# Kernel optimization log

Measured on AMD Instinct MI355X. Metric: run time of the kernel, lower is better.

The kernel has to match this reference:

```python
import math
import jax, jax.numpy as jnp
from jax import lax


D_MODEL = 2048
BATCH = 2
SEQ = 4096
DEPTH = 4

N_MIXERS = 4
HEAD_DIM = 128
N_SB_HEADS = D_MODEL // HEAD_DIM
N_FOX_HEADS = D_MODEL // HEAD_DIM
SWA_HEAD_DIM = 64
N_SWA_HEADS = D_MODEL // SWA_HEAD_DIM
N_SWA_KV_HEADS = N_SWA_HEADS // 8
WINDOW = 128
MLA_HEADS = D_MODEL // 128
Q_LORA = D_MODEL // 4
KV_LORA = D_MODEL // 8
QK_NOPE = 128
QK_ROPE = 64
V_HEAD = 128
ROPE_THETA = 10000.0
MEM_LEN = 256
MEM_HEADS = 4
MEM_HEAD_DIM = 128
D_FF = ((8 * D_MODEL // 3 + 255) // 256) * 256
CONV_WIDTH = 3
NUM_BUCKETS = 32
MAX_DISTANCE = 128
Q_BLOCK = 128
EPS = 1e-6

SB_W = N_SB_HEADS * HEAD_DIM
FOX_W = N_FOX_HEADS * HEAD_DIM
SWA_W = N_SWA_HEADS * SWA_HEAD_DIM
SWA_KV_W = N_SWA_KV_HEADS * SWA_HEAD_DIM
MLA_W = MLA_HEADS * V_HEAD
MEM_W = MEM_HEADS * MEM_HEAD_DIM


def _n_uses(m):
    return (DEPTH - m + N_MIXERS - 1) // N_MIXERS


def _rmsnorm(x, g):
    x32 = x.astype(jnp.float32)
    y = x32 * lax.rsqrt(jnp.mean(x32 * x32, axis=-1, keepdims=True) + EPS)
    return y.astype(x.dtype) * g


def _to_blocks(a):
    B, H, S = a.shape[:3]
    a = a.reshape((B, H, S // Q_BLOCK, Q_BLOCK) + a.shape[3:])
    return jnp.moveaxis(a, 2, 0)


def _from_blocks(a):
    nb, B, H, qb = a.shape[:4]
    return jnp.moveaxis(a, 0, 2).reshape((B, H, nb * qb) + a.shape[4:])


def _stick_breaking_attention(q, k, v):
    S = q.shape[2]
    scale = q.shape[-1] ** -0.5
    kpos = jnp.arange(S)

    def block(xs):
        qb, i = xs
        qpos = i * Q_BLOCK + jnp.arange(Q_BLOCK)
        z = jnp.einsum('bhqd,bhkd->bhqk', qb, k).astype(jnp.float32) * scale
        strict = kpos[None, :] < qpos[:, None]
        log_keep = jnp.where(strict, jax.nn.log_sigmoid(-z), 0.0)
        log_after = lax.cumsum(log_keep, axis=3, reverse=True) - log_keep
        a = jnp.where(strict, jnp.exp(jax.nn.log_sigmoid(z) + log_after), 0.0)
        return jnp.einsum('bhqk,bhkd->bhqd', a.astype(v.dtype), v)

    out = lax.map(block, (_to_blocks(q), jnp.arange(S // Q_BLOCK)))
    return _from_blocks(out)


def _causal_softmax_attention(q, k, v, log_fcum=None):
    S = q.shape[2]
    scale = q.shape[-1] ** -0.5
    kpos = jnp.arange(S)
    nb = S // Q_BLOCK

    def block(xs):
        qb, i = xs[0], xs[1]
        qpos = i * Q_BLOCK + jnp.arange(Q_BLOCK)
        logits = jnp.einsum('bhqd,bhkd->bhqk', qb, k).astype(jnp.float32) * scale
        if log_fcum is not None:
            logits = logits + (xs[2][..., :, None] - log_fcum[:, :, None, :])
        logits = jnp.where(kpos[None, :] <= qpos[:, None], logits, -jnp.inf)
        p = jax.nn.softmax(logits, axis=-1)
        return jnp.einsum('bhqk,bhkd->bhqd', p.astype(v.dtype), v)

    if log_fcum is None:
        xs = (_to_blocks(q), jnp.arange(nb))
    else:
        xs = (_to_blocks(q), jnp.arange(nb), _to_blocks(log_fcum))
    return _from_blocks(lax.map(block, xs))


def _memory_attention(q_mem, mem_h, w_mem_kv):
    B, S, _ = q_mem.shape
    q = q_mem.reshape(B, S, MEM_HEADS, MEM_HEAD_DIM)
    kv = (mem_h @ w_mem_kv).reshape(B, mem_h.shape[1], 2, MEM_HEADS, MEM_HEAD_DIM)
    logits = jnp.einsum('bshd,bmhd->bhsm', q, kv[:, :, 0]).astype(jnp.float32) * MEM_HEAD_DIM ** -0.5
    p = jax.nn.softmax(logits, axis=-1)
    o = jnp.einsum('bhsm,bmhd->bshd', p.astype(q.dtype), kv[:, :, 1])
    return o.reshape(B, S, MEM_W)


def _heads(t, n, d):
    B, S, _ = t.shape
    return t.reshape(B, S, n, d).transpose(0, 2, 1, 3)


def _merge_heads(t):
    B, H, S, d = t.shape
    return t.transpose(0, 2, 1, 3).reshape(B, S, H * d)


def _sb_mixer(h, mem_h, w_in, w_mem_kv, w_out):
    q, k, v, q_mem = jnp.split(h @ w_in, [SB_W, 2 * SB_W, 3 * SB_W], axis=-1)
    o = _stick_breaking_attention(_heads(q, N_SB_HEADS, HEAD_DIM), _heads(k, N_SB_HEADS, HEAD_DIM),
                                  _heads(v, N_SB_HEADS, HEAD_DIM))
    o_mem = _memory_attention(q_mem, mem_h, w_mem_kv)
    return jnp.concatenate([_merge_heads(o), o_mem], axis=-1) @ w_out


def _fox_mixer(h, mem_h, w_in, b_f, w_mem_kv, w_out):
    q, k, v, f_logit, q_mem = jnp.split(
        h @ w_in, [FOX_W, 2 * FOX_W, 3 * FOX_W, 3 * FOX_W + N_FOX_HEADS], axis=-1)
    log_f = jax.nn.log_sigmoid((f_logit + b_f).astype(jnp.float32))
    log_fcum = jnp.cumsum(log_f, axis=1).transpose(0, 2, 1)
    o = _causal_softmax_attention(_heads(q, N_FOX_HEADS, HEAD_DIM), _heads(k, N_FOX_HEADS, HEAD_DIM),
                                  _heads(v, N_FOX_HEADS, HEAD_DIM), log_fcum)
    o_mem = _memory_attention(q_mem, mem_h, w_mem_kv)
    return jnp.concatenate([_merge_heads(o), o_mem], axis=-1) @ w_out


def _t5_bucket(dist):
    max_exact = NUM_BUCKETS // 2
    d = jnp.maximum(dist, 1).astype(jnp.float32)
    large = max_exact + (jnp.log(d / max_exact) / math.log(MAX_DISTANCE / max_exact)
                         * (NUM_BUCKETS - max_exact)).astype(jnp.int32)
    return jnp.where(dist < max_exact, dist, jnp.minimum(large, NUM_BUCKETS - 1))


def _swa_mixer(h, mem_h, rel_bias, w_in, sinks, w_mem_kv, w_out):
    B, S, _ = h.shape
    q, k, v, q_mem = jnp.split(h @ w_in, [SWA_W, SWA_W + SWA_KV_W, SWA_W + 2 * SWA_KV_W], axis=-1)
    nb = S // WINDOW
    G = N_SWA_HEADS // N_SWA_KV_HEADS
    qb = q.reshape(B, nb, WINDOW, N_SWA_KV_HEADS, G, SWA_HEAD_DIM)

    def window_keys(t):
        t = jnp.pad(t.reshape(B, S, N_SWA_KV_HEADS, SWA_HEAD_DIM), ((0, 0), (WINDOW, 0), (0, 0), (0, 0)))
        t = t.reshape(B, nb + 1, WINDOW, N_SWA_KV_HEADS, SWA_HEAD_DIM)
        return jnp.concatenate([t[:, :-1], t[:, 1:]], axis=2)

    kw, vw = window_keys(k), window_keys(v)
    logits = jnp.einsum('bnqhgd,bnkhd->bnhgqk', qb, kw).astype(jnp.float32) * SWA_HEAD_DIM ** -0.5
    qi = jnp.arange(WINDOW)[:, None]
    kj = jnp.arange(2 * WINDOW)[None, :]
    dist = WINDOW + qi - kj
    band = (dist >= 0) & (dist < WINDOW)
    real = (jnp.arange(nb)[:, None, None] * WINDOW + kj[None] - WINDOW) >= 0
    mask = band[None] & real
    bias = rel_bias[_t5_bucket(jnp.maximum(dist, 0))]
    bias = bias.transpose(2, 0, 1).reshape(N_SWA_KV_HEADS, G, WINDOW, 2 * WINDOW)
    logits = jnp.where(mask[None, :, None, None], logits + bias.astype(jnp.float32), -jnp.inf)
    sink = sinks.reshape(N_SWA_KV_HEADS, G)[None, None, :, :, None, None].astype(jnp.float32)
    m = jnp.maximum(jnp.max(logits, axis=-1, keepdims=True), sink)
    p = jnp.exp(logits - m)
    w = p / (jnp.sum(p, axis=-1, keepdims=True) + jnp.exp(sink - m))
    o = jnp.einsum('bnhgqk,bnkhd->bnqhgd', w.astype(vw.dtype), vw).reshape(B, S, SWA_W)
    o_mem = _memory_attention(q_mem, mem_h, w_mem_kv)
    return jnp.concatenate([o, o_mem], axis=-1) @ w_out


def _rope(x, positions):
    half = x.shape[-1] // 2
    inv_freq = ROPE_THETA ** (-jnp.arange(half, dtype=jnp.float32) / half)
    ang = positions.astype(jnp.float32)[:, :, None, None] * inv_freq
    cos, sin = jnp.cos(ang).astype(x.dtype), jnp.sin(ang).astype(x.dtype)
    x1, x2 = x[..., :half], x[..., half:]
    return jnp.concatenate([x1 * cos - x2 * sin, x2 * cos + x1 * sin], axis=-1)


def _mla_mixer(h, mem_h, positions, w_in, q_norm, w_uq, kv_norm, w_ukv, w_mem_kv, w_out):
    B, S, _ = h.shape
    c_q, c_kv, k_rope, q_mem = jnp.split(
        h @ w_in, [Q_LORA, Q_LORA + KV_LORA, Q_LORA + KV_LORA + QK_ROPE], axis=-1)
    q = (_rmsnorm(c_q, q_norm) @ w_uq).reshape(B, S, MLA_HEADS, QK_NOPE + QK_ROPE)
    kv = (_rmsnorm(c_kv, kv_norm) @ w_ukv).reshape(B, S, MLA_HEADS, QK_NOPE + V_HEAD)
    q_nope, q_pe = jnp.split(q, [QK_NOPE], axis=-1)
    k_nope, v = jnp.split(kv, [QK_NOPE], axis=-1)
    q_pe = _rope(q_pe, positions)
    k_pe = _rope(k_rope[:, :, None, :], positions)
    q = jnp.concatenate([q_nope, q_pe], axis=-1)
    k = jnp.concatenate([k_nope, jnp.broadcast_to(k_pe, (B, S, MLA_HEADS, QK_ROPE))], axis=-1)
    o = _causal_softmax_attention(q.transpose(0, 2, 1, 3), k.transpose(0, 2, 1, 3), v.transpose(0, 2, 1, 3))
    o_mem = _memory_attention(q_mem, mem_h, w_mem_kv)
    return jnp.concatenate([_merge_heads(o), o_mem], axis=-1) @ w_out


def _conv_ffn(h, w_up, conv_w, conv_b, w_down):
    S = h.shape[1]
    u = h @ w_up
    up = jnp.pad(u, ((0, 0), (CONV_WIDTH - 1, 0), (0, 0)))
    c = conv_b
    for tap in range(CONV_WIDTH):
        c = c + conv_w[tap] * up[:, tap:tap + S]
    gate, val = jnp.split(c, [D_FF], axis=-1)
    return (jax.nn.silu(gate) * val) @ w_down


def setup_inputs(seed: int = 0) -> dict:
    key = jax.random.key(seed)
    ks = iter(jax.random.split(key, 32))
    f32 = jnp.float32

    def w(shape, fan_in):
        return jax.random.normal(next(ks), shape, f32) * fan_in ** -0.5

    def gain(shape):
        return 1.0 + 0.05 * jax.random.normal(next(ks), shape, f32)

    na, nb, nc, nd = _n_uses(0), _n_uses(1), _n_uses(2), _n_uses(3)
    x = jax.random.normal(next(ks), (BATCH, SEQ, D_MODEL), f32)
    mem = jax.random.normal(next(ks), (BATCH, MEM_LEN, D_MODEL), f32)
    positions = (jax.random.randint(next(ks), (BATCH, 1), 0, 1024, dtype=jnp.int32)
                 + jnp.arange(SEQ, dtype=jnp.int32)[None, :])
    rel_bias = 0.5 * jax.random.normal(next(ks), (NUM_BUCKETS, N_SWA_HEADS), f32)
    attn_norm = gain((DEPTH, D_MODEL))
    mem_norm = gain((DEPTH, D_MODEL))
    w_mem_kv = w((DEPTH, D_MODEL, 2 * MEM_W), D_MODEL)
    ffn_norm = gain((DEPTH, D_MODEL))
    ffn_w_up = w((DEPTH, D_MODEL, 2 * D_FF), D_MODEL)
    ffn_conv_w = w((DEPTH, CONV_WIDTH, 2 * D_FF), CONV_WIDTH)
    ffn_conv_b = 0.02 * jax.random.normal(next(ks), (DEPTH, 2 * D_FF), f32)
    ffn_w_down = w((DEPTH, D_FF, D_MODEL), D_FF)
    final_norm = gain((D_MODEL,))
    sb_w_in = w((na, D_MODEL, 3 * SB_W + MEM_W), D_MODEL)
    sb_w_out = w((na, SB_W + MEM_W, D_MODEL), SB_W + MEM_W)
# ... rest of the reference not shown
```

## Files before the change

kernel.hip:

```cpp
#include <hip/hip_runtime.h>
#include <hip/hip_cooperative_groups.h>
#include <cstdio>
#include <cstdint>
namespace cg = cooperative_groups;

#ifndef N_LAUNCH_MODE
#define N_LAUNCH_MODE 1
#endif

#ifndef RESCALE_ALWAYS
#define RESCALE_ALWAYS 1
#endif
#ifndef PROBE_GEMM_REPS
#define PROBE_GEMM_REPS 1
#endif
#ifndef PROBE_SYNC_EXTRA
#define PROBE_SYNC_EXTRA 0
#endif
#ifndef PROBE_ATT_REPS
#define PROBE_ATT_REPS 1
#endif
#define LAS __attribute__((address_space(3)))
typedef unsigned short bf16_t;
typedef short bf16x8 __attribute__((ext_vector_type(8)));
// ... 184 lines not shown
            f32x4 pa[4], pb[4];
#pragma unroll
            for (int i = 0; i < 4; ++i) { const unsigned qo = (row0 + h * HALF + i * 16) * 32u + fq * 8u; pa[i] = *(const f32x4*)(ssq + qo); pb[i] = *(const f32x4*)(ssq + qo + 4u); }
#pragma unroll
            for (int i = 0; i < 4; ++i) { float t = ((pa[i][0] + pa[i][1]) + (pa[i][2] + pa[i][3])) + ((pb[i][0] + pb[i][1]) + (pb[i][2] + pb[i][3]));
                t += __shfl_xor(t, 16); t += __shfl_xor(t, 32); const float rsr = rsqrtf(t * (1.f / 2048.f) + 1e-6f);
#pragma unroll
                for (int bj = 0; bj < 2; ++bj)
#pragma unroll
                    for (int n = 0; n < 2; ++n) { const f32x4 v = acc[h][bj][i][n] * rsr; pk[h][bj][i][n].x = cvt_pk_bf16(v[0], v[1]); pk[h][bj][i][n].y = cvt_pk_bf16(v[2], v[3]); } }
            __builtin_amdgcn_sched_barrier(0);
        }
#pragma unroll
        for (int n = 0; n < 2; ++n) {
            __builtin_amdgcn_sched_barrier(0);
            const unsigned ch = ch0 + 4u * n;
            const f32x4 wg0 = *(const f32x4*)(cw + ch), wg1 = *(const f32x4*)(cw + (11264u + ch)), wg2 = *(const f32x4*)(cw + (22528u + ch)), bg = *(const f32x4*)(cb + ch);
            const f32x4 wv0 = *(const f32x4*)(cw + (5632u + ch)), wv1 = *(const f32x4*)(cw + (16896u + ch)), wv2 = *(const f32x4*)(cw + (28160u + ch)), bv = *(const f32x4*)(cb + (5632u + ch));
#pragma unroll
            for (int ai = 0; ai < 2; ++ai) {
                u32x2 gp = (u32x2){0u, 0u}, vp = gp;
#pragma unroll
                for (int m = 0; m < 4; ++m) {
                    const unsigned row = row0 + ai * HALF + m * 16;
                    const u32x2 gc = pk[ai][0][m][n], vc = pk[ai][1][m][n];
                    u32x2 g1, g2, v1, v2;
#pragma unroll
                    for (int q = 0; q < 2; ++q) {
                        const unsigned a1 = ror1(gc[q]), b1 = ror1(gp[q]), a2 = ror2(gc[q]), b2 = ror2(gp[q]);
                        const unsigned c1 = ror1(vc[q]), d1 = ror1(vp[q]), c2 = ror2(vc[q]), d2 = ror2(vp[q]);
                        g1[q] = fr >= 1 ? a1 : b1; g2[q] = fr >= 2 ? a2 : b2; v1[q] = fr >= 1 ? c1 : d1; v2[q] = fr >= 2 ? c2 : d2;
                    }
                    float o[4];
#pragma unroll
                    for (int j = 0; j < 4; ++j) {
                        const int q = j >> 1; const bool hi = j & 1;
                        const float g0f = hi ? bf_hi(gc[q]) : bf_lo(gc[q]), g1f = hi ? bf_hi(g1[q]) : bf_lo(g1[q]), g2f = hi ? bf_hi(g2[q]) : bf_lo(g2[q]);
                        const float v0f = hi ? bf_hi(vc[q]) : bf_lo(vc[q]), v1f = hi ? bf_hi(v1[q]) : bf_lo(v1[q]), v2f = hi ? bf_hi(v2[q]) : bf_lo(v2[q]);
                        const float cg = bg[j] + wg0[j] * g2f + wg1[j] * g1f + wg2[j] * g0f;
                        const float cv = bv[j] + wv0[j] * v2f + wv1[j] * v1f + wv2[j] * v0f;
                        o[j] = __fdividef(cg, 1.f + __expf(-cg)) * cv;
                    }
                    { u32x2 w; w.x = cvt_pk_bf16(o[0], o[1]); w.y = cvt_pk_bf16(o[2], o[3]); *(u32x2*)(G + (row * 5632u + ch)) = w; }
                    if ((m == 0 && fr < 2) || (m == 3 && fr >= 14)) {
                        const unsigned slot = (m == 0) ? (unsigned)fr : (unsigned)(fr - 12), uo = ((row >> 6) * 4u + slot) * 11264u + ch;
                        *(u32x2*)(US + uo) = gc; *(u32x2*)(US + (uo + 5632u)) = vc;
                    }
                    gp = gc; vp = vc;
                    __builtin_amdgcn_sched_barrier(0);
                }
            }
        }
    }
    template <int KIND> __device__ __forceinline__ void run(const f32x4 (&acc)[2][2][4][2], const Unit& u, int wr, int wc, int fr, int fq) const {
        const int row0 = u.pm * BM + wr * 64 + fr, col0 = u.pn * BM + wc * 32 + 8 * fq;
        if (KIND == 2) { ffn_gate(acc, u, wr, wc, fr, fq); return; }
        if (KIND == 0) {
            const int sm = u.which ? smode2 : smode, ld = u.which ? ldc2 : ldc; bf16_t* Oo = u.which ? O2 : O;
            LAS float* wsc = (LAS float*)(lds + 131072) + (wr * 4 + wc) * 64;
            if (sm == 2) {
                const int i = fq * 16 + fr, tok = u.pn * BM + wc * 32 + (i & 31) + (i >> 5) * HALF;
                float t = 0.f;
#pragma unroll
                for (int j = 0; j < 8; ++j) { const f32x4 a = *(const f32x4*)(ssq + (size_t)tok * 32 + 4 * j); t += (a[0] + a[1]) + (a[2] + a[3]); }
                wsc[i] = rsqrtf(t * (1.f / 2048.f) + 1e-6f);
                asm volatile("s_waitcnt lgkmcnt(0)" ::: "memory");
            }
            float rs8[8];
            if (sm == 1) {
                f32x4 pa[8], pb[8];
#pragma unroll
                for (int i = 0; i < 8; ++i) { const float* q = ssq + (size_t)(row0 + (i >> 2) * HALF + (i & 3) * 16) * 32 + fq * 8; pa[i] = *(const f32x4*)q; pb[i] = *(const f32x4*)(q + 4); }
#pragma unroll
                for (int i = 0; i < 8; ++i) { float t = ((pa[i][0] + pa[i][1]) + (pa[i][2] + pa[i][3])) + ((pb[i][0] + pb[i][1]) + (pb[i][2] + pb[i][3]));
                    t += __shfl_xor(t, 16); t += __shfl_xor(t, 32); rs8[i] = rsqrtf(t * (1.f / 2048.f) + 1e-6f); }
            } else {
#pragma unroll
                for (int i = 0; i < 8; ++i) rs8[i] = 1.f;
            }
#pragma unroll
            for (int ai = 0; ai < 2; ++ai)
#pragma unroll
                for (int m = 0; m < 4; ++m) { const int row = row0 + ai * HALF + m * 16; bf16_t* rowp = Oo + (size_t)row * ld + col0;
                    const float rsr = rs8[ai * 4 + m];
#pragma unroll
                    for (int bj = 0; bj < 2; ++bj) { f32x4 v0 = acc[ai][bj][m][0] * rsr, v1 = acc[ai][bj][m][1] * rsr;
                        if (sm == 2) { const f32x4 q0 = *(const LAS f32x4*)(wsc + bj * 32 + 8 * fq), q1 = *(const LAS f32x4*)(wsc + bj * 32 + 8 * fq + 4); v0 = v0 * q0; v1 = v1 * q1; }
                        u32x4 w; w.x = cvt_pk_bf16(v0[0], v0[1]); w.y = cvt_pk_bf16(v0[2], v0[3]); w.z = cvt_pk_bf16(v1[0], v1[1]); w.w = cvt_pk_bf16(v1[2], v1[3]);
                        *(u32x4*)(rowp + bj * HALF) = w; } }
            if (sm == 2) asm volatile("s_waitcnt lgkmcnt(0)" ::: "memory");
        } else {
#pragma unroll
            for (int ai = 0; ai < 2; ++ai)
#pragma unroll
                for (int m = 0; m < 4; ++m) { const int row = row0 + ai * HALF + m * 16; float* rowp = X + (size_t)row * ldc + col0; bf16_t* bp = XB + (size_t)row * ldc + col0;
                    float ss = 0.f;
#pragma unroll
                    for (int bj = 0; bj < 2; ++bj) {
                        f32x4* p0 = (f32x4*)(rowp + bj * HALF); f32x4* p1 = (f32x4*)(rowp + bj * HALF + 4);
                        const f32x4 v0 = *p0 + acc[ai][bj][m][0], v1 = *p1 + acc[ai][bj][m][1];
                        *p0 = v0; *p1 = v1;
                        ss += (v0[0] * v0[0] + v0[1] * v0[1]) + (v0[2] * v0[2] + v0[3] * v0[3]) + (v1[0] * v1[0] + v1[1] * v1[1]) + (v1[2] * v1[2] + v1[3] * v1[3]);
                        u32x4 w; w.x = cvt_pk_bf16(v0[0], v0[1]); w.y = cvt_pk_bf16(v0[2], v0[3]); w.z = cvt_pk_bf16(v1[0], v1[1]); w.w = cvt_pk_bf16(v1[2], v1[3]);
                        *(u32x4*)(bp + bj * HALF) = w;
                    }
                    ss += __shfl_xor(ss, 16); ss += __shfl_xor(ss, 32);
                    if (fq == 0) ssq[(size_t)row * 32 + u.pn * 4 + wc] = ss;
                }
        }
    }
};

template <int KIND> __device__ __forceinline__ void gemm_phase(LAS unsigned char* lds, const Gemm g, const Order& S, const Epi& E) {
    const int tid = otid(), wid = __builtin_amdgcn_readfirstlane(tid >> 6), lane = tid & 63, wr = wid >> 2, wc = wid & 3, fr = lane & 15, fq = lane >> 4;
    const int K = g.K, nt = K / BK;
    unsigned voffA[2], voffB[2];
#pragma unroll
    for (int i = 0; i < 2; ++i) { int R, C; stage_rc(tid * 16 + i * 8192, R, C); const int Rb = (R & ~31) + perm32(R & 31);
        voffA[i] = (unsigned)(R * K + C) * 2u; voffB[i] = (unsigned)(Rb * K + C) * 2u; }
    const size_t kstep = (size_t)(BK * 2);
    const size_t hstep = (size_t)HALF * K * 2;
    const size_t tstep = 2 * hstep;
    const unsigned ldsw = (unsigned)wid * 1024u;
    const int aoff = lds_byte(wr * 64 + fr, fq * 8), boff = lds_byte(wc * 32 + fr, fq * 8);
#define PG8_SA(b, h) (((b) * 2 + (h)) * HTB)
#define PG8_SB(b, h) ((4 + (b) * 2 + (h)) * HTB)
#define PG8_STAGE(bufoff, gbase, voff) do { _Pragma("unroll") for (int _i = 0; _i < 2; ++_i) \
        __builtin_amdgcn_global_load_lds((const unsigned*)((const char*)(gbase) + (voff)[_i]), (LAS unsigned*)(lds + (bufoff) + ldsw + _i * 8192), 16, 0, 0); } while (0)
#define PG8_LDA(dst, b, h) do { _Pragma("unroll") for (int m = 0; m < 4; ++m) _Pragma("unroll") for (int k = 0; k < 2; ++k) dst[m][k] = *(const LAS bf16x8*)(lds + PG8_SA(b, h) + aoff + m * 2048 + k * 1024); } while (0)
#define PG8_LDB(dst, b, h) do { _Pragma("unroll") for (int n = 0; n < 2; ++n) _Pragma("unroll") for (int k = 0; k < 2; ++k) dst[n][k] = *(const LAS bf16x8*)(lds + PG8_SB(b, h) + boff + n * 2048 + k * 1024); } while (0)
#define PG8_MMA(ai, bj, At, Bt) do { __builtin_amdgcn_s_setprio(1); _Pragma("unroll") for (int m = 0; m < 4; ++m) _Pragma("unroll") for (int n = 0; n < 2; ++n) _Pragma("unroll") for (int k = 0; k < 2; ++k) \
        acc[ai][bj][m][n] = __builtin_amdgcn_mfma_f32_16x16x32_bf16(Bt[n][k], At[m][k], acc[ai][bj][m][n], 0, 0, 0); __builtin_amdgcn_s_setprio(0); } while (0)
#define PG8_WAIT_V(n) asm volatile("s_waitcnt vmcnt(" #n ")" ::: "memory")
#define PG8_WAIT_L(n) asm volatile("s_waitcnt lgkmcnt(" #n ")" ::: "memory")
#define PG8_BAR __builtin_amdgcn_s_barrier()
#define PG8_SCHED __builtin_amdgcn_sched_barrier(0)
    Unit cur, nxt; int ui = 0;
    if (!S.next(0, cur)) return;
    f32x4 acc[2][2][4][2];
#pragma unroll
    for (int a = 0; a < 2; ++a)
#pragma unroll
        for (int b = 0; b < 2; ++b)
#pragma unroll
            for (int m = 0; m < 4; ++m)
#pragma unroll
                for (int n = 0; n < 2; ++n) acc[a][b][m][n] = (f32x4){0.f, 0.f, 0.f, 0.f};
    bf16x8 At[4][2], B0[2][2], B1[2][2];
    const char* cA = (const char*)(cur.which ? g.A2 : g.A) + (size_t)cur.pm * tstep; const char* cB = (const char*)(cur.which ? g.Bt2 : g.Bt) + (size_t)cur.pn * tstep;
    PG8_STAGE(PG8_SB(0, 0), cB, voffB); PG8_STAGE(PG8_SA(0, 0), cA, voffA); PG8_STAGE(PG8_SB(0, 1), cB + hstep, voffB); PG8_STAGE(PG8_SA(0, 1), cA + hstep, voffA);
    if (wr == 1) PG8_BAR;
    PG8_WAIT_V(4); PG8_BAR;
    PG8_STAGE(PG8_SB(1, 0), cB + kstep, voffB); PG8_STAGE(PG8_SA(1, 0), cA + kstep, voffA); PG8_STAGE(PG8_SB(1, 1), cB + hstep + kstep, voffB);
    PG8_WAIT_V(6); PG8_BAR;
    for (;;) {
        const bool has_next = S.next(ui + 1, nxt);
        const char* nA = has_next ? (const char*)(nxt.which ? g.A2 : g.A) + (size_t)nxt.pm * tstep : cA; const char* nB = has_next ? (const char*)(nxt.which ? g.Bt2 : g.Bt) + (size_t)nxt.pn * tstep : cB;
        for (int t = 0; t < nt; t += 2) {
            const bool last = (t == nt - 2);
            const char* a1 = cA + (size_t)(t + 1) * kstep;
            const char* a2 = last ? nA : cA + (size_t)(t + 2) * kstep; const char* b2 = last ? nB : cB + (size_t)(t + 2) * kstep;
            const char* a3 = a2 + kstep; const char* b3 = b2 + kstep;
            PG8_LDB(B0, 0, 0); PG8_SCHED; PG8_LDA(At, 0, 0); PG8_STAGE(PG8_SA(1, 1), a1 + hstep, voffA);
            PG8_WAIT_L(8); PG8_BAR; PG8_WAIT_L(0); PG8_MMA(0, 0, At, B0); PG8_BAR; PG8_SCHED;
            PG8_LDB(B1, 0, 1); PG8_STAGE(PG8_SB(0, 0), b2, voffB);
            PG8_BAR; PG8_WAIT_L(0); PG8_MMA(0, 1, At, B1); PG8_BAR;
            PG8_LDA(At, 0, 1); PG8_STAGE(PG8_SA(0, 0), a2, voffA);
            PG8_BAR; PG8_WAIT_L(0); PG8_MMA(1, 0, At, B0); PG8_BAR; PG8_SCHED;
            PG8_STAGE(PG8_SB(0, 1), b2 + hstep, voffB);
            PG8_WAIT_V(6); PG8_BAR; PG8_MMA(1, 1, At, B1); PG8_BAR;
            PG8_LDB(B0, 1, 0); PG8_SCHED; PG8_LDA(At, 1, 0); PG8_STAGE(PG8_SA(0, 1), a2 + hstep, voffA);
            PG8_WAIT_L(8); PG8_BAR; PG8_WAIT_L(0); PG8_MMA(0, 0, At, B0); PG8_BAR; PG8_SCHED;
            PG8_LDB(B1, 1, 1); PG8_STAGE(PG8_SB(1, 0), b3, voffB);
            PG8_BAR; PG8_WAIT_L(0); PG8_MMA(0, 1, At, B1); PG8_BAR;
            PG8_LDA(At, 1, 1); PG8_STAGE(PG8_SA(1, 0), a3, voffA);
            PG8_BAR; PG8_WAIT_L(0); PG8_MMA(1, 0, At, B0); PG8_BAR; PG8_SCHED;
            PG8_STAGE(PG8_SB(1, 1), b3 + hstep, voffB);
            PG8_WAIT_V(6); PG8_BAR; PG8_MMA(1, 1, At, B1); PG8_BAR;
        }
        E.template run<KIND>(acc, cur, wr, wc, fr, fq);
        if (!has_next) break;
#pragma unroll
        for (int a = 0; a < 2; ++a)
#pragma unroll
            for (int b = 0; b < 2; ++b)
#pragma unroll
                for (int m = 0; m < 4; ++m)
#pragma unroll
                    for (int n = 0; n < 2; ++n) acc[a][b][m][n] = (f32x4){0.f, 0.f, 0.f, 0.f};
        cur = nxt; cA = nA; cB = nB; ++ui;
    }
    PG8_WAIT_V(0);
    if (wr == 0) PG8_BAR;
    PG8_BAR;
#undef PG8_SA
#undef PG8_SB
#undef PG8_STAGE
#undef PG8_LDA
#undef PG8_LDB
#undef PG8_MMA
#undef PG8_WAIT_V
#undef PG8_WAIT_L
#undef PG8_BAR
#undef PG8_SCHED
}
}

struct GemmDesc { const bf16_t* A; const bf16_t* Bt; int M, N, K; int kind; bf16_t* O; float* X; int ldc; int diag; int smode; };

struct Seg { const float* src; bf16_t* dst; const float* gain; int K, ldw, c0, ncols, rep, cstride, dstride, nitems; };
constexpr int NSEG = 37;

__device__ __forceinline__ void set_seg(LAS Seg* s, const float* src, bf16_t* dst, int K, int ldw, int c0, int ncols, int rep = 1, int cstride = 0, int dstride = 0, const float* gain = nullptr) {
    { int z = 0; asm volatile("" : "+v"(z)); K += z; ldw += z; c0 += z; ncols += z; rep += z; cstride += z; dstride += z; }
    { unsigned long long u0 = (unsigned long long)src, u1 = (unsigned long long)dst, u2 = (unsigned long long)gain; asm volatile("" : "+v"(u0), "+v"(u1), "+v"(u2));
      src = (const float*)u0; dst = (bf16_t*)u1; gain = (const float*)u2; }
    s->src = src; s->dst = dst; s->gain = gain; s->K = K; s->ldw = ldw; s->c0 = c0; s->ncols = ncols; s->rep = rep; s->cstride = cstride; s->dstride = dstride; s->nitems = (K / 64) * (ncols / 64) * rep;
}
__device__ void build_segs(const Params& p, LAS Seg* sg) {
    unsigned char* ws = p.ws; int n = 0;
    for (int i = 0; i < 4; ++i) {
        set_seg(sg + n++, p.in[I_WUP] + (size_t)i * 2048 * 11264, (bf16_t*)(ws + W_UP) + (size_t)i * 11264 * 2048, 2048, 11264, 0, 128, 44, 128, 256, p.in[I_FFN_NORM] + i * 2048);
        set_seg(sg + n++, p.in[I_WUP] + (size_t)i * 2048 * 11264, (bf16_t*)(ws + W_UP) + (size_t)i * 11264 * 2048 + (size_t)128 * 2048, 2048, 11264, 5632, 128, 44, 128, 256, p.in[I_FFN_NORM] + i * 2048);
        set_seg(sg + n++, p.in[I_WDOWN] + (size_t)i * 5632 * 2048, (bf16_t*)(ws + W_DOWN) + (size_t)i * 2048 * 5632, 5632, 2048, 0, 2048);
    }
    set_seg(sg + n++, p.in[I_SB_IN], (bf16_t*)(ws + W_SB_IN1), 2048, 6656, 0, 4096, 1, 0, 0, p.in[I_ATTN_NORM] + 0 * 2048);
    set_seg(sg + n++, p.in[I_SB_IN], (bf16_t*)(ws + W_SB_IN1) + (size_t)4096 * 2048, 2048, 6656, 6144, 512, 1, 0, 0, p.in[I_ATTN_NORM] + 0 * 2048);
    set_seg(sg + n++, p.in[I_SB_IN], (bf16_t*)(ws + W_SB_V), 2048, 6656, 4096, 2048, 1, 0, 0, p.in[I_ATTN_NORM] + 0 * 2048);
    set_seg(sg + n++, p.in[I_SB_OUT], (bf16_t*)(ws + W_SB_OUT), 2560, 2048, 0, 2048);
    set_seg(sg + n++, p.in[I_FOX_IN], (bf16_t*)(ws + W_FOX_IN1), 2048, 6672, 0, 4096, 1, 0, 0, p.in[I_ATTN_NORM] + 1 * 2048);
    set_seg(sg + n++, p.in[I_FOX_IN], (bf16_t*)(ws + W_FOX_IN1) + (size_t)4096 * 2048, 2048, 6672, 6160, 512, 1, 0, 0, p.in[I_ATTN_NORM] + 1 * 2048);
    set_seg(sg + n++, p.in[I_FOX_IN], (bf16_t*)(ws + W_FOX_V), 2048, 6672, 4096, 2048, 1, 0, 0, p.in[I_ATTN_NORM] + 1 * 2048);
    set_seg(sg + n++, p.in[I_FOX_OUT], (bf16_t*)(ws + W_FOX_OUT), 2560, 2048, 0, 2048);
    set_seg(sg + n++, p.in[I_SWA_IN], (bf16_t*)(ws + W_SWA_IN1), 2048, 3072, 0, 2304, 1, 0, 0, p.in[I_ATTN_NORM] + 2 * 2048);
    set_seg(sg + n++, p.in[I_SWA_IN], (bf16_t*)(ws + W_SWA_IN1) + (size_t)2304 * 2048, 2048, 3072, 2560, 512, 1, 0, 0, p.in[I_ATTN_NORM] + 2 * 2048);
    set_seg(sg + n++, p.in[I_SWA_IN], (bf16_t*)(ws + W_SWA_V), 2048, 3072, 2304, 256, 1, 0, 0, p.in[I_ATTN_NORM] + 2 * 2048);
    set_seg(sg + n++, p.in[I_SWA_OUT], (bf16_t*)(ws + W_SWA_OUT), 2560, 2048, 0, 2048);
    set_seg(sg + n++, p.in[I_MLA_IN], (bf16_t*)(ws + W_MLA_IN), 2048, 1344, 0, 1344, 1, 0, 0, p.in[I_ATTN_NORM] + 3 * 2048);
    set_seg(sg + n++, p.in[I_MLA_UQ], (bf16_t*)(ws + W_MLA_UQ), 512, 3072, 0, 3072);
    set_seg(sg + n++, p.in[I_MLA_UKV], (bf16_t*)(ws + W_MLA_KN), 256, 4096, 0, 128, 16, 256, 128);
    set_seg(sg + n++, p.in[I_MLA_UKV], (bf16_t*)(ws + W_MLA_V), 256, 4096, 128, 128, 16, 256, 128);
    set_seg(sg + n++, p.in[I_MLA_OUT], (bf16_t*)(ws + W_MLA_OUT), 2560, 2048, 0, 2048);
// ... 160 lines not shown
    const int gw = blockIdx.x * NWAVE + wave, NGW = gridDim.x * NWAVE;
    const bf16_t* pr = (const bf16_t*)(p.ws + OFF_PROJ);
    for (int row = gw; row < T; row += NGW) {
        const bf16_t* rp = pr + (size_t)row * 1536;
        { const u32x4 a = *(const u32x4*)(rp + lane * 8); float v[8];
#pragma unroll
          for (int e = 0; e < 4; ++e) { v[2 * e] = bf_lo(a[e]); v[2 * e + 1] = bf_hi(a[e]); }
          float ss = 0.f;
#pragma unroll
          for (int e = 0; e < 8; ++e) ss += v[e] * v[e];
          const float rs = rsqrtf(wave_sum(ss) * (1.f / 512.f) + 1e-6f);
          const f32x4 g0 = *(const f32x4*)(p.in[I_MLA_QN] + lane * 8), g1 = *(const f32x4*)(p.in[I_MLA_QN] + lane * 8 + 4);
          u32x4 w; w.x = cvt_pk_bf16(v[0] * rs * g0[0], v[1] * rs * g0[1]); w.y = cvt_pk_bf16(v[2] * rs * g0[2], v[3] * rs * g0[3]);
          w.z = cvt_pk_bf16(v[4] * rs * g1[0], v[5] * rs * g1[1]); w.w = cvt_pk_bf16(v[6] * rs * g1[2], v[7] * rs * g1[3]);
          *(u32x4*)((bf16_t*)(p.ws + OFF_CQN) + (size_t)row * 512 + lane * 8) = w; }
        { const u32x2 a = *(const u32x2*)(rp + 512 + lane * 4); float v[4] = {bf_lo(a.x), bf_hi(a.x), bf_lo(a.y), bf_hi(a.y)};
          const float ss = v[0] * v[0] + v[1] * v[1] + v[2] * v[2] + v[3] * v[3];
          const float rs = rsqrtf(wave_sum(ss) * (1.f / 256.f) + 1e-6f);
          const f32x4 g0 = *(const f32x4*)(p.in[I_MLA_KVN] + lane * 4);
          u32x2 w; w.x = cvt_pk_bf16(v[0] * rs * g0[0], v[1] * rs * g0[1]); w.y = cvt_pk_bf16(v[2] * rs * g0[2], v[3] * rs * g0[3]);
          *(u32x2*)((bf16_t*)(p.ws + OFF_CKVN) + (size_t)row * 256 + lane * 4) = w; }
        if (lane < 32) {
            const float x1 = __uint_as_float((unsigned)rp[768 + lane] << 16), x2 = __uint_as_float((unsigned)rp[800 + lane] << 16);
            const float pos = (float)((const int*)p.in[I_POS])[row]; float s, c; sincos_big(pos * rope_inv_freq(lane), s, c);
            bf16_t* ko = (bf16_t*)(p.ws + OFF_KPE) + (size_t)row * 64;
            const unsigned w = cvt_pk_bf16(x1 * c - x2 * s, x2 * c + x1 * s);
            ko[lane] = (bf16_t)(w & 0xffffu); ko[32 + lane] = (bf16_t)(w >> 16);
        }
    }
}

struct AttnArgs {
    const bf16_t* q; int ldq, qoff;
    const bf16_t* k; int ldk, koff;
    const bf16_t* k2;
    const bf16_t* vt; int ldvt, vrow0, vcol_base;
    int qrow_base, krow_base;
    bf16_t* o; int ocol;
    int q0;
    const float* lfc; const float* biasrow; float sink; const int* pos;
    float scale;
};

#ifndef NQB_SB
#define NQB_SB 2
#endif
#ifndef NQB_FOX
#define NQB_FOX 2
#endif
#ifndef NQB_SWA
#define NQB_SWA 2
#endif
#ifndef NQB_MLA
#define NQB_MLA 1
#endif
#ifndef NQB_MEM
#define NQB_MEM 1
#endif
template <int MODE, int NQB, int NNB, bool MASKED>
__device__ __forceinline__ void att_scores(f32x4 (&st)[4][NQB], f32x4 (&oacc)[NNB][NQB], float (&mrun)[NQB], float (&lsum)[NQB], float (&carry)[NQB], const float (&ct)[NQB],
                                           int wr0, int r, int quad, int kt, float scale2, LAS unsigned char* tbl) {
    const int key0 = kt * 64 + quad * 16;
#pragma unroll
    for (int qb = 0; qb < NQB; ++qb) {
        const int t = wr0 + qb * 16 + r;
        if (MODE == 0) {
            float pe = 1.f;
#pragma unroll
            for (int kb = 3; kb >= 0; --kb)
#pragma unroll
                for (int j = 3; j >= 0; --j) {
                    const float u = __builtin_amdgcn_fmed3f(st[kb][qb][j] * scale2, -115.f, 115.f);
                    const float e = fast_exp2(u);
                    float beta = __builtin_amdgcn_rcpf(1.f + e), omb = e * beta;
                    if (MASKED) { const bool valid = (key0 + kb * 4 + j) < t; beta = valid ? beta : 0.f; omb = valid ? omb : 1.f; }
                    st[kb][qb][j] = beta * pe;
                    pe *= omb;
                }
            const float g0 = pe, g1 = __shfl_xor(g0, 16), g2 = __shfl_xor(g0, 32), g3 = __shfl_xor(g0, 48);
            const float Tt = (g0 * g1) * (g2 * g3);
            const float Hh = (((quad ^ 1) > quad) ? g1 : 1.f) * (((quad ^ 2) > quad) ? g2 : 1.f) * (((quad ^ 3) > quad) ? g3 : 1.f);
            const float mul = Hh * carry[qb];
#pragma unroll
            for (int kb = 0; kb < 4; ++kb)
#pragma unroll
                for (int j = 0; j < 4; ++j) st[kb][qb][j] *= mul;
            carry[qb] *= Tt;
        } else {
            float mx = -INFINITY;
#pragma unroll
            for (int kb = 0; kb < 4; ++kb) {
                f32x4 cs = (f32x4){0.f, 0.f, 0.f, 0.f};
                if (MODE == 1) cs = *(const LAS f32x4*)(tbl + (kt * 64 + quad * 16 + kb * 4) * 4);
#pragma unroll
                for (int j = 0; j < 4; ++j) {
                    const int key = key0 + kb * 4 + j;
                    float v = st[kb][qb][j] * scale2;
                    if (MODE == 1) v += ct[qb] - cs[j];
                    if (MODE == 2) { const int dist = t - key; const bool valid = dist >= 0 && dist < 128; const int di = dist < 0 ? 0 : (dist > 127 ? 127 : dist); v += ((const LAS float*)tbl)[di]; v = valid ? v : -INFINITY; }
                    else if (MASKED) v = (key <= t) ? v : -INFINITY;
                    st[kb][qb][j] = v; mx = fmaxf(mx, v);
                }
            }
            mx = fmaxf(mx, __shfl_xor(mx, 16)); mx = fmaxf(mx, __shfl_xor(mx, 32));
            const float m_old = mrun[qb], m_new = fmaxf(m_old, mx), m_use = (m_new == -INFINITY) ? 0.f : m_new;
            const float alpha = fast_exp2(m_old - m_use);
            mrun[qb] = m_new;
            float ps = 0.f;
#pragma unroll
            for (int kb = 0; kb < 4; ++kb)
#pragma unroll
                for (int j = 0; j < 4; ++j) { const float pv = fast_exp2(st[kb][qb][j] - m_use); st[kb][qb][j] = pv; ps += pv; }
            lsum[qb] = lsum[qb] * alpha + ps;
            if (RESCALE_ALWAYS || __builtin_amdgcn_ballot_w64(m_new != m_old) != 0ull) {
#pragma unroll
                for (int nb = 0; nb < NNB; ++nb) oacc[nb][qb] = oacc[nb][qb] * alpha;
            }
        }
    }
}

template <int MODE, int NQB>
__device__ __forceinline__ void attn_item(LAS unsigned char* lds, const AttnArgs& a) {
    constexpr int WROWS = 16 * NQB, QR = 128 * NQB;
    constexpr int DK = (MODE == 2) ? 64 : (MODE == 3 ? 192 : 128);
    constexpr int DV = (MODE == 2) ? 64 : 128;
    constexpr int NKK = DK / 32, NNB = DV / 16;
    constexpr int K128_BYTES = (MODE == 2) ? 0 : 16384;
    constexpr int K64_BYTES = (MODE == 2 || MODE == 3) ? 8192 : 0;
    constexpr int KT_BYTES = K128_BYTES + K64_BYTES, VT_BYTES = DV * 128, BUF_BYTES = KT_BYTES + VT_BYTES + 256;
    constexpr int NP128 = K128_BYTES / 8192, NPV = VT_BYTES / 8192;
    constexpr int NBUF = 3, TBL_OFF = NBUF * BUF_BYTES;
    constexpr int NDMA = NP128 + (K64_BYTES ? 1 : 0) + NPV;
    const int tid = otid(), wave = __builtin_amdgcn_readfirstlane(tid >> 6), lane = tid & 63, r = lane & 15, quad = lane >> 4;
    const int wr0 = a.q0 + wave * WROWS;
    int kt_hi, kt_lo, wkt_hi, wkt_lo;
    if (MODE == 4) { kt_lo = 0; kt_hi = 3; wkt_lo = 0; wkt_hi = 3; }
    else if (MODE == 2) { kt_hi = (a.q0 + QR - 1) >> 6; kt_lo = a.q0 >= 128 ? (a.q0 - 128) >> 6 : 0; wkt_hi = (wr0 + WROWS - 1) >> 6; wkt_lo = wr0 >= 127 ? (wr0 - 127) >> 6 : 0; }
    else { kt_hi = (a.q0 + QR - 1) >> 6; kt_lo = 0; wkt_hi = (wr0 + WROWS - 1) >> 6; wkt_lo = 0; }

    unsigned ko128[NP128 > 0 ? NP128 : 1], ko64 = 0, vo[NPV];
#pragma unroll
    for (int i = 0; i < NP128; ++i) { const int s = (wave + 8 * i) * 64 + lane, row = s >> 4, cp = s & 15, c = cp ^ (row & 15), krow = ((row >> 2) & 3) * 16 + (row >> 4) * 4 + (row & 3); ko128[i] = (unsigned)(krow * a.ldk + c * 8) * 2u; }
    if (K64_BYTES) { const int s = wave * 64 + lane, row = s >> 3, cp = s & 7, c = cp ^ ((row >> 1) & 7), krow = ((row >> 2) & 3) * 16 + (row >> 4) * 4 + (row & 3); ko64 = (unsigned)(krow * (MODE == 3 ? 64 : a.ldk) + c * 8) * 2u; }
#pragma unroll
    for (int i = 0; i < NPV; ++i) { const int s = (wave + 8 * i) * 64 + lane, row = s >> 3, cp = s & 7, c = cp ^ ((row >> 1) & 7); vo[i] = (unsigned)(row * a.ldvt + c * 8) * 2u; }
    const int x128 = quad ^ r, x64 = quad ^ (r >> 1), y0 = (quad * 2) ^ (r >> 1);
    const int krd128 = r * 256, krd64 = r * 128, vrd = r * 128;

    bf16x8 qf[NQB][NKK];
#pragma unroll
    for (int qb = 0; qb < NQB; ++qb) {
        const int t = wr0 + qb * 16 + r;
        const bf16_t* qp = a.q + (size_t)(a.qrow_base + t) * a.ldq + a.qoff;
#pragma unroll
        for (int kk = 0; kk < (MODE == 3 ? 4 : NKK); ++kk) qf[qb][kk] = *(const bf16x8*)(qp + kk * 32 + quad * 8);
        if (MODE == 3) {
            const bf16x8 c1 = *(const bf16x8*)(qp + 128 + quad * 8), c2 = *(const bf16x8*)(qp + 160 + quad * 8);
            const float pos = (float)a.pos[t];
            bf16x8 o1, o2;
#pragma unroll
            for (int e = 0; e < 8; e += 2) {
                float s0, c0, s1, cc1; sincos_big(pos * rope_inv_freq(quad * 8 + e), s0, c0); sincos_big(pos * rope_inv_freq(quad * 8 + e + 1), s1, cc1);
                const float x10 = __uint_as_float((unsigned)(unsigned short)c1[e] << 16), x20 = __uint_as_float((unsigned)(unsigned short)c2[e] << 16);
                const float x11 = __uint_as_float((unsigned)(unsigned short)c1[e + 1] << 16), x21 = __uint_as_float((unsigned)(unsigned short)c2[e + 1] << 16);
                const unsigned wa = cvt_pk_bf16(x10 * c0 - x20 * s0, x11 * cc1 - x21 * s1), wb = cvt_pk_bf16(x20 * c0 + x10 * s0, x21 * cc1 + x11 * s1);
                o1[e] = (short)(wa & 0xffffu); o1[e + 1] = (short)(wa >> 16); o2[e] = (short)(wb & 0xffffu); o2[e + 1] = (short)(wb >> 16);
            }
            qf[qb][NKK - 2] = o1; qf[qb][NKK - 1] = o2;
        }
    }
    f32x4 oacc[NNB][NQB];
#pragma unroll
    for (int nb = 0; nb < NNB; ++nb)
#pragma unroll
        for (int qb = 0; qb < NQB; ++qb) oacc[nb][qb] = (f32x4){0.f, 0.f, 0.f, 0.f};
    float mrun[NQB], lsum[NQB], carry[NQB], ct[NQB];
#pragma unroll
    for (int qb = 0; qb < NQB; ++qb) {
        mrun[qb] = (MODE == 2) ? a.sink * LOG2E : -INFINITY; lsum[qb] = (MODE == 2 && quad == 0) ? 1.f : 0.f; carry[qb] = 1.f;
        ct[qb] = (MODE == 1) ? a.lfc[wr0 + qb * 16 + r] * LOG2E : 0.f;
    }
    if (MODE == 2) { if (tid < 128) ((LAS float*)(lds + TBL_OFF))[tid] = a.biasrow[tid] * LOG2E; }
    const float scale2 = (MODE == 0) ? -a.scale * LOG2E : a.scale * LOG2E;

    const char* kbase = (const char*)(a.k + (size_t)a.krow_base * a.ldk + a.koff);
    const char* k2base = (MODE == 3) ? (const char*)(a.k2 + (size_t)a.krow_base * 64) : kbase;
    const char* vbase = (const char*)(a.vt + (size_t)a.vrow0 * a.ldvt + a.vcol_base);
#define ATT_DMA(kt_, buf_) do { LAS unsigned char* bp = lds + (buf_) * BUF_BYTES + wave * 1024; \
        const char* kg = kbase + (size_t)(kt_) * 64 * a.ldk * 2; \
        _Pragma("unroll") for (int i = 0; i < NP128; ++i) __builtin_amdgcn_global_load_lds((const unsigned*)(kg + ko128[i]), (LAS unsigned*)(bp + i * 8192), 16, 0, 0); \
        if (K64_BYTES) { const char* k2g = (MODE == 3) ? k2base + (size_t)(kt_) * 64 * 64 * 2 : kg; \
            __builtin_amdgcn_global_load_lds((const unsigned*)(k2g + ko64), (LAS unsigned*)(bp + K128_BYTES), 16, 0, 0); } \
        const char* vg = vbase + (size_t)(kt_) * 64 * 2; \
        _Pragma("unroll") for (int i = 0; i < NPV; ++i) __builtin_amdgcn_global_load_lds((const unsigned*)(vg + vo[i]), (LAS unsigned*)(bp + KT_BYTES + i * 8192), 16, 0, 0); \
    } while (0)
#define ATT_WAIT_TILE(more_) do { if (more_) { if (NDMA == 2) asm volatile("s_waitcnt vmcnt(2) lgkmcnt(0)" ::: "memory"); else if (NDMA == 4) asm volatile("s_waitcnt vmcnt(4) lgkmcnt(0)" ::: "memory"); \
            else asm volatile("s_waitcnt vmcnt(5) lgkmcnt(0)" ::: "memory"); } else asm volatile("s_waitcnt vmcnt(0) lgkmcnt(0)" ::: "memory"); \
        __builtin_amdgcn_s_barrier(); asm volatile("" ::: "memory"); } while (0)

    const int n_tiles = kt_hi - kt_lo + 1;
    if (MODE == 1) { const int n4 = (a.q0 + QR) >> 2; for (int i = tid; i < n4; i += NTHR) *(LAS f32x4*)(lds + TBL_OFF + i * 16) = *(const f32x4*)(a.lfc + i * 4) * LOG2E; }
    asm volatile("s_waitcnt vmcnt(0)" ::: "memory");
    ATT_DMA(kt_hi, 0);
    if (n_tiles > 1) ATT_DMA(kt_hi - 1, 1);
    ATT_WAIT_TILE(n_tiles > 1);
    int cur = 0;
    for (int it = 0; it < n_tiles; ++it) {
        const int kt = kt_hi - it;
        if (it + 2 < n_tiles) { const int b2 = cur + 2 >= NBUF ? cur + 2 - NBUF : cur + 2; ATT_DMA(kt - 2, b2); }
        if (kt >= wkt_lo && kt <= wkt_hi) {
            LAS unsigned char* kbuf = lds + cur * BUF_BYTES; LAS unsigned char* vbuf = kbuf + KT_BYTES;
            f32x4 st[4][NQB];
#pragma unroll
            for (int kb = 0; kb < 4; ++kb)
#pragma unroll
                for (int qb = 0; qb < NQB; ++qb) st[kb][qb] = (f32x4){0.f, 0.f, 0.f, 0.f};
#pragma unroll
            for (int kb = 0; kb < 4; ++kb) {
#pragma unroll
                for (int kk = 0; kk < NKK; ++kk) {
                    bf16x8 af;
                    if (MODE == 2) af = *(const LAS bf16x8*)(kbuf + kb * 2048 + krd64 + ((x64 ^ (kk * 4)) * 16));
                    else if (MODE == 3 && kk >= 4) af = *(const LAS bf16x8*)(kbuf + K128_BYTES + kb * 2048 + krd64 + ((x64 ^ ((kk - 4) * 4)) * 16));
                    else af = *(const LAS bf16x8*)(kbuf + kb * 4096 + krd128 + ((x128 ^ (kk * 4)) * 16));
#pragma unroll
                    for (int qb = 0; qb < NQB; ++qb) st[kb][qb] = __builtin_amdgcn_mfma_f32_16x16x32_bf16(af, qf[qb][kk], st[kb][qb], 0, 0, 0);
                }
            }
            const bool need_mask = (MODE == 2) ? true : (MODE == 4) ? false : (kt * 64 + 63 >= wr0);
            if (need_mask) att_scores<MODE, NQB, NNB, true>(st, oacc, mrun, lsum, carry, ct, wr0, r, quad, kt, scale2, lds + TBL_OFF);
            else att_scores<MODE, NQB, NNB, false>(st, oacc, mrun, lsum, carry, ct, wr0, r, quad, kt, scale2, lds + TBL_OFF);
#pragma unroll
            for (int k2 = 0; k2 < 2; ++k2) {
                bf16x8 pf[NQB];
#pragma unroll
                for (int qb = 0; qb < NQB; ++qb) {
                    u32x4 w; w.x = cvt_pk_bf16(st[2 * k2][qb][0], st[2 * k2][qb][1]); w.y = cvt_pk_bf16(st[2 * k2][qb][2], st[2 * k2][qb][3]);
                    w.z = cvt_pk_bf16(st[2 * k2 + 1][qb][0], st[2 * k2 + 1][qb][1]); w.w = cvt_pk_bf16(st[2 * k2 + 1][qb][2], st[2 * k2 + 1][qb][3]);
                    pf[qb] = __builtin_bit_cast(bf16x8, w);
                }
                const int vof = vrd + ((y0 ^ k2) * 16);
#pragma unroll
                for (int nb = 0; nb < NNB; ++nb) {
                    const bf16x8 vf = *(const LAS bf16x8*)(vbuf + nb * 2048 + vof);
#pragma unroll
                    for (int qb = 0; qb < NQB; ++qb) oacc[nb][qb] = __builtin_amdgcn_mfma_f32_16x16x32_bf16(vf, pf[qb], oacc[nb][qb], 0, 0, 0);
                }
            }
        }
        ATT_WAIT_TILE(it + 2 < n_tiles);
        cur = cur + 1 == NBUF ? 0 : cur + 1;
    }
#undef ATT_DMA
#undef ATT_WAIT_TILE
#pragma unroll
    for (int qb = 0; qb < NQB; ++qb) {
        float inv = 1.f;
        if (MODE != 0) { float l = lsum[qb]; l += __shfl_xor(l, 16); l += __shfl_xor(l, 32); inv = 1.f / l; }
        const int t = wr0 + qb * 16 + r;
        bf16_t* op = a.o + (size_t)(a.qrow_base + t) * ATTW + a.ocol + quad * 4;
#pragma unroll
        for (int nb = 0; nb < NNB; ++nb) { const f32x4 v = oacc[nb][qb] * inv; u32x2 w; w.x = cvt_pk_bf16(v[0], v[1]); w.y = cvt_pk_bf16(v[2], v[3]); *(u32x2*)(op + nb * 16) = w; }
    }
}

__device__ __forceinline__ void mem_attn_item(const Params& p, LAS unsigned char* lds, int layer, int idx, const bf16_t* q, int ldq, int qoff) {
    constexpr int NQBLK = SEQ / (128 * NQB_MEM);
    const int qblk = idx % NQBLK, mh = (idx / NQBLK) & 3, b = idx / (4 * NQBLK);
    AttnArgs a;
    a.q = q; a.ldq = ldq; a.qoff = qoff + mh * 128;
    a.k = (const bf16_t*)(p.ws + OFF_MEMK); a.ldk = 2048; a.koff = layer * 512 + mh * 128; a.k2 = nullptr;
    a.vt = (const bf16_t*)(p.ws + OFF_MEMVT); a.ldvt = 2048; a.vrow0 = layer * 512 + mh * 128; a.vcol_base = layer * 512 + b * 256;
    a.qrow_base = b * SEQ; a.krow_base = layer * 512 + b * 256;
    a.o = (bf16_t*)(p.ws + OFF_ATT); a.ocol = 2048 + mh * 128; a.q0 = qblk * 128 * NQB_MEM;
    a.lfc = nullptr; a.biasrow = nullptr; a.sink = 0.f; a.pos = nullptr; a.scale = 0.08838834764831845f;
    attn_item<4, NQB_MEM>(lds, a);
}

__device__ void phase_attn(const Params& p, LAS unsigned char* lds, int layer) {
    const bf16_t* proj = (const bf16_t*)(p.ws + OFF_PROJ);
    if (layer == 2) {
        constexpr int NQBLK = SEQ / (128 * NQB_SWA);
        for (int idx = blockIdx.x; idx < 64 * NQBLK; idx += gridDim.x) {
            const int qblk = idx % NQBLK, head = (idx / NQBLK) & 31, b = idx / (32 * NQBLK), kvh = head >> 3;
            AttnArgs a;
            a.q = proj; a.ldq = 2816; a.qoff = head * 64;
            a.k = proj; a.ldk = 2816; a.koff = 2048 + kvh * 64; a.k2 = nullptr;
            a.vt = (const bf16_t*)(p.ws + OFF_VT); a.ldvt = T; a.vrow0 = kvh * 64; a.vcol_base = b * SEQ;
            a.qrow_base = b * SEQ; a.krow_base = b * SEQ;
            a.o = (bf16_t*)(p.ws + OFF_ATT); a.ocol = head * 64; a.q0 = qblk * 128 * NQB_SWA;
            a.lfc = nullptr; a.biasrow = (const float*)(p.ws + OFF_BIAST) + head * 128; a.sink = p.in[I_SWA_SINKS][head]; a.pos = nullptr; a.scale = 0.125f;
            attn_item<2, NQB_SWA>(lds, a);
        }
    } else {
        const int nqb = layer == 0 ? NQB_SB : layer == 1 ? NQB_FOX : NQB_MLA, NQBLK = SEQ / (128 * nqb);
        for (int ps = blockIdx.x; ps < 32 * (NQBLK / 2); ps += gridDim.x) {
            const int xcd = ps & 7, j = ps >> 3, combo = xcd * 4 + (j & 3), pair = j >> 2, b = combo >> 4, head = combo & 15;
// ... 161 lines not shown
```

Baseline: 5.077 ms.

## Seed residual GEMM accumulators from X, remap attention key layout, widen MLA query blocking

The residual-add GEMM epilogue now starts the accumulators from the existing residual X instead of zero, so the epilogue no longer has to reload X before writing. The attention kernel drops the permuted K-row layout: keys are now ordered kb*16+quad*4 instead of quad*16+kb*4. The stick-breaking carry/prefix logic is reworked per key block to match, and V fragments are now read as two 8-byte halves instead of one 16-byte load. NQB_MLA goes from 1 to 2 query blocks per wave, raising register pressure in exchange for more reuse of K/V tiles.

```diff
diff --git a/kernel.hip b/kernel.hip
--- a/kernel.hip
+++ b/kernel.hip
@@ -260,6 +260,20 @@
             }
         }
     }
+    template <int KIND> __device__ __forceinline__ void init_acc(f32x4 (&acc)[2][2][4][2], const Unit& u, int wr, int wc, int fr, int fq) const {
+        const int row0 = u.pm * BM + wr * 64 + fr, col0 = u.pn * BM + wc * 32 + 8 * fq;
+#pragma unroll
+        for (int ai = 0; ai < 2; ++ai)
+#pragma unroll
+            for (int bj = 0; bj < 2; ++bj)
+#pragma unroll
+                for (int m = 0; m < 4; ++m)
+#pragma unroll
+                    for (int n = 0; n < 2; ++n) {
+                        if (KIND == 1) acc[ai][bj][m][n] = *(const f32x4*)(X + (size_t)(row0 + ai * HALF + m * 16) * ldc + col0 + bj * HALF + 4 * n);
+                        else acc[ai][bj][m][n] = (f32x4){0.f, 0.f, 0.f, 0.f};
+                    }
+    }
     template <int KIND> __device__ __forceinline__ void run(const f32x4 (&acc)[2][2][4][2], const Unit& u, int wr, int wc, int fr, int fq) const {
         const int row0 = u.pm * BM + wr * 64 + fr, col0 = u.pn * BM + wc * 32 + 8 * fq;
         if (KIND == 2) { ffn_gate(acc, u, wr, wc, fr, fq); return; }
@@ -306,7 +320,7 @@
 #pragma unroll
                     for (int bj = 0; bj < 2; ++bj) {
                         f32x4* p0 = (f32x4*)(rowp + bj * HALF); f32x4* p1 = (f32x4*)(rowp + bj * HALF + 4);
-                        const f32x4 v0 = *p0 + acc[ai][bj][m][0], v1 = *p1 + acc[ai][bj][m][1];
+                        const f32x4 v0 = acc[ai][bj][m][0], v1 = acc[ai][bj][m][1];
                         *p0 = v0; *p1 = v1;
                         ss += (v0[0] * v0[0] + v0[1] * v0[1]) + (v0[2] * v0[2] + v0[3] * v0[3]) + (v1[0] * v1[0] + v1[1] * v1[1]) + (v1[2] * v1[2] + v1[3] * v1[3]);
                         u32x4 w; w.x = cvt_pk_bf16(v0[0], v0[1]); w.y = cvt_pk_bf16(v0[2], v0[3]); w.z = cvt_pk_bf16(v1[0], v1[1]); w.w = cvt_pk_bf16(v1[2], v1[3]);
@@ -346,14 +360,7 @@
     Unit cur, nxt; int ui = 0;
     if (!S.next(0, cur)) return;
     f32x4 acc[2][2][4][2];
-#pragma unroll
-    for (int a = 0; a < 2; ++a)
-#pragma unroll
-        for (int b = 0; b < 2; ++b)
-#pragma unroll
-            for (int m = 0; m < 4; ++m)
-#pragma unroll
-                for (int n = 0; n < 2; ++n) acc[a][b][m][n] = (f32x4){0.f, 0.f, 0.f, 0.f};
+    E.template init_acc<KIND>(acc, cur, wr, wc, fr, fq);
     bf16x8 At[4][2], B0[2][2], B1[2][2];
     const char* cA = (const char*)(cur.which ? g.A2 : g.A) + (size_t)cur.pm * tstep; const char* cB = (const char*)(cur.which ? g.Bt2 : g.Bt) + (size_t)cur.pn * tstep;
     PG8_STAGE(PG8_SB(0, 0), cB, voffB); PG8_STAGE(PG8_SA(0, 0), cA, voffA); PG8_STAGE(PG8_SB(0, 1), cB + hstep, voffB); PG8_STAGE(PG8_SA(0, 1), cA + hstep, voffA);
@@ -388,14 +395,7 @@
         }
         E.template run<KIND>(acc, cur, wr, wc, fr, fq);
         if (!has_next) break;
-#pragma unroll
-        for (int a = 0; a < 2; ++a)
-#pragma unroll
-            for (int b = 0; b < 2; ++b)
-#pragma unroll
-                for (int m = 0; m < 4; ++m)
-#pragma unroll
-                    for (int n = 0; n < 2; ++n) acc[a][b][m][n] = (f32x4){0.f, 0.f, 0.f, 0.f};
+        E.template init_acc<KIND>(acc, nxt, wr, wc, fr, fq);
         cur = nxt; cA = nA; cB = nB; ++ui;
     }
     PG8_WAIT_V(0);
@@ -662,7 +662,7 @@
 #define NQB_SWA 2
 #endif
 #ifndef NQB_MLA
-#define NQB_MLA 1
+#define NQB_MLA 2
 #endif
 #ifndef NQB_MEM
 #define NQB_MEM 1
@@ -670,41 +670,51 @@
 template <int MODE, int NQB, int NNB, bool MASKED>
 __device__ __forceinline__ void att_scores(f32x4 (&st)[4][NQB], f32x4 (&oacc)[NNB][NQB], float (&mrun)[NQB], float (&lsum)[NQB], float (&carry)[NQB], const float (&ct)[NQB],
                                            int wr0, int r, int quad, int kt, float scale2, LAS unsigned char* tbl) {
-    const int key0 = kt * 64 + quad * 16;
+    const int key0 = kt * 64 + quad * 4;
 #pragma unroll
     for (int qb = 0; qb < NQB; ++qb) {
         const int t = wr0 + qb * 16 + r;
         if (MODE == 0) {
-            float pe = 1.f;
-#pragma unroll
-            for (int kb = 3; kb >= 0; --kb)
+            float gprod[4];
+#pragma unroll
+            for (int kb = 0; kb < 4; ++kb) {
+                float pe = 1.f;
 #pragma unroll
                 for (int j = 3; j >= 0; --j) {
                     const float u = __builtin_amdgcn_fmed3f(st[kb][qb][j] * scale2, -115.f, 115.f);
                     const float e = fast_exp2(u);
                     float beta = __builtin_amdgcn_rcpf(1.f + e), omb = e * beta;
-                    if (MASKED) { const bool valid = (key0 + kb * 4 + j) < t; beta = valid ? beta : 0.f; omb = valid ? omb : 1.f; }
+                    if (MASKED) { const bool valid = (key0 + kb * 16 + j) < t; beta = valid ? beta : 0.f; omb = valid ? omb : 1.f; }
                     st[kb][qb][j] = beta * pe;
                     pe *= omb;
                 }
-            const float g0 = pe, g1 = __shfl_xor(g0, 16), g2 = __shfl_xor(g0, 32), g3 = __shfl_xor(g0, 48);
-            const float Tt = (g0 * g1) * (g2 * g3);
-            const float Hh = (((quad ^ 1) > quad) ? g1 : 1.f) * (((quad ^ 2) > quad) ? g2 : 1.f) * (((quad ^ 3) > quad) ? g3 : 1.f);
-            const float mul = Hh * carry[qb];
-#pragma unroll
-            for (int kb = 0; kb < 4; ++kb)
+                gprod[kb] = pe;
+            }
+            float Hh[4], Tt[4];
+#pragma unroll
+            for (int kb = 0; kb < 4; ++kb) {
+                const float g0 = gprod[kb], g1 = __shfl_xor(g0, 16), g2 = __shfl_xor(g0, 32), g3 = __shfl_xor(g0, 48);
+                Tt[kb] = (g0 * g1) * (g2 * g3);
+                Hh[kb] = (((quad ^ 1) > quad) ? g1 : 1.f) * (((quad ^ 2) > quad) ? g2 : 1.f) * (((quad ^ 3) > quad) ? g3 : 1.f);
+            }
+            float Bs = carry[qb];
+#pragma unroll
+            for (int kb = 3; kb >= 0; --kb) {
+                const float mul = Hh[kb] * Bs;
 #pragma unroll
                 for (int j = 0; j < 4; ++j) st[kb][qb][j] *= mul;
-            carry[qb] *= Tt;
+                Bs *= Tt[kb];
+            }
+            carry[qb] = Bs;
         } else {
             float mx = -INFINITY;
 #pragma unroll
             for (int kb = 0; kb < 4; ++kb) {
                 f32x4 cs = (f32x4){0.f, 0.f, 0.f, 0.f};
-                if (MODE == 1) cs = *(const LAS f32x4*)(tbl + (kt * 64 + quad * 16 + kb * 4) * 4);
+                if (MODE == 1) cs = *(const LAS f32x4*)(tbl + (kt * 64 + kb * 16 + quad * 4) * 4);
 #pragma unroll
                 for (int j = 0; j < 4; ++j) {
-                    const int key = key0 + kb * 4 + j;
+                    const int key = key0 + kb * 16 + j;
                     float v = st[kb][qb][j] * scale2;
                     if (MODE == 1) v += ct[qb] - cs[j];
                     if (MODE == 2) { const int dist = t - key; const bool valid = dist >= 0 && dist < 128; const int di = dist < 0 ? 0 : (dist > 127 ? 127 : dist); v += ((const LAS float*)tbl)[di]; v = valid ? v : -INFINITY; }
@@ -751,12 +761,12 @@
 
     unsigned ko128[NP128 > 0 ? NP128 : 1], ko64 = 0, vo[NPV];
 #pragma unroll
-    for (int i = 0; i < NP128; ++i) { const int s = (wave + 8 * i) * 64 + lane, row = s >> 4, cp = s & 15, c = cp ^ (row & 15), krow = ((row >> 2) & 3) * 16 + (row >> 4) * 4 + (row & 3); ko128[i] = (unsigned)(krow * a.ldk + c * 8) * 2u; }
-    if (K64_BYTES) { const int s = wave * 64 + lane, row = s >> 3, cp = s & 7, c = cp ^ ((row >> 1) & 7), krow = ((row >> 2) & 3) * 16 + (row >> 4) * 4 + (row & 3); ko64 = (unsigned)(krow * (MODE == 3 ? 64 : a.ldk) + c * 8) * 2u; }
+    for (int i = 0; i < NP128; ++i) { const int s = (wave + 8 * i) * 64 + lane, row = s >> 4, cp = s & 15, c = cp ^ (row & 15); ko128[i] = (unsigned)(row * a.ldk + c * 8) * 2u; }
+    if (K64_BYTES) { const int s = wave * 64 + lane, row = s >> 3, cp = s & 7, c = cp ^ ((row >> 1) & 7); ko64 = (unsigned)(row * (MODE == 3 ? 64 : a.ldk) + c * 8) * 2u; }
 #pragma unroll
     for (int i = 0; i < NPV; ++i) { const int s = (wave + 8 * i) * 64 + lane, row = s >> 3, cp = s & 7, c = cp ^ ((row >> 1) & 7); vo[i] = (unsigned)(row * a.ldvt + c * 8) * 2u; }
-    const int x128 = quad ^ r, x64 = quad ^ (r >> 1), y0 = (quad * 2) ^ (r >> 1);
-    const int krd128 = r * 256, krd64 = r * 128, vrd = r * 128;
+    const int x128 = quad ^ r, x64 = quad ^ (r >> 1), y0 = (quad >> 1) ^ (r >> 1);
+    const int krd128 = r * 256, krd64 = r * 128, vrd = r * 128 + (quad & 1) * 8;
 
     bf16x8 qf[NQB][NKK];
 #pragma unroll
@@ -850,10 +860,11 @@
                     w.z = cvt_pk_bf16(st[2 * k2 + 1][qb][0], st[2 * k2 + 1][qb][1]); w.w = cvt_pk_bf16(st[2 * k2 + 1][qb][2], st[2 * k2 + 1][qb][3]);
                     pf[qb] = __builtin_bit_cast(bf16x8, w);
                 }
-                const int vof = vrd + ((y0 ^ k2) * 16);
+                const int vlo = vrd + ((y0 ^ (k2 * 4)) * 16), vhi = vrd + (((y0 ^ 2) ^ (k2 * 4)) * 16);
 #pragma unroll
                 for (int nb = 0; nb < NNB; ++nb) {
-                    const bf16x8 vf = *(const LAS bf16x8*)(vbuf + nb * 2048 + vof);
+                    const u32x2 lo = *(const LAS u32x2*)(vbuf + nb * 2048 + vlo), hi = *(const LAS u32x2*)(vbuf + nb * 2048 + vhi);
+                    const bf16x8 vf = __builtin_bit_cast(bf16x8, (u32x4){lo.x, lo.y, hi.x, hi.y});
 #pragma unroll
                     for (int qb = 0; qb < NQB; ++qb) oacc[nb][qb] = __builtin_amdgcn_mfma_f32_16x16x32_bf16(vf, pf[qb], oacc[nb][qb], 0, 0, 0);
                 }
```

After: 4.963 ms. 2.2% less time.
